# Optimization experiments

Hardware: AMD Instinct MI355X
Metric: run time of the kernel (lower is better)

## Reference

```python
"""Hybrid chunk-causal streaming-encoder block (DEPTH layers, parallel head groups).

Per layer:
  x = x + 1/2 * SwiGLU_1(RMSNorm(x))                      (macaron half-step FFN)
  h = RMSNorm(x); P = h @ W_in                              (one combined projection)
     P columns -> [pool group | GLA q | GLA k | GLA v | GLA out-gate | GLA low-rank forget gate]
     pool group : 4 channel groups, trailing causal means over 2/4/8/16 frames minus the token,
                  per-group linear map, per-channel scale
     GLA group  : 4 heads, gated linear attention with diagonal low-rank forget gate,
                  chunk-causal over chunks of CHUNK frames, per-head RMSNorm, swish output gate
  x = x + concat(pool, gla) @ W_out                         (one output projection)
  x = x + CrossAttn(RMSNorm(x), RMSNorm(mem))               (4 heads, 256 memory tokens)
  x = x + 1/2 * SwiGLU_2(RMSNorm(x))
out = RMSNorm(x)

Inputs: x (BATCH, SEQ, D_MODEL) f32, mem (BATCH, MEM_LEN, D_MODEL) f32, per-layer weights stacked on a
leading DEPTH axis. Output: (BATCH, SEQ, D_MODEL).
"""
import jax, jax.numpy as jnp
from jax import lax

D_MODEL = 2048
BATCH = 2
SEQ = 8192
DEPTH = 1

CHUNK = 64
MEM_LEN = 256
D_MIX = D_MODEL
D_POOL = D_MIX // 2
POOL_WINDOWS = (2, 4, 8, 16)
N_POOL_GROUPS = len(POOL_WINDOWS)
POOL_GROUP = D_POOL // N_POOL_GROUPS
D_GLA = D_MIX - D_POOL
GLA_HEADS = 4
GLA_DV = D_GLA // GLA_HEADS
GLA_DK = GLA_DV // 2
D_GLA_K = GLA_HEADS * GLA_DK
GLA_GATE_RANK = 16
GLA_GATE_TEMP = 16.0
XATTN_HEADS = 4
XATTN_HEAD_DIM = D_MODEL // XATTN_HEADS
D_FF = ((8 * D_MODEL // 3 + 255) // 256) * 256
RMS_EPS = 1e-6
IN_SPLITS = (D_POOL,
             D_POOL + D_GLA_K,
             D_POOL + 2 * D_GLA_K,
             D_POOL + 2 * D_GLA_K + D_GLA,
             D_POOL + 2 * D_GLA_K + 2 * D_GLA)
IN_COLS = D_POOL + 2 * D_GLA_K + 2 * D_GLA + GLA_GATE_RANK


def rms_norm(x, gain):
    xf = x.astype(jnp.float32)
    y = xf * lax.rsqrt(jnp.mean(xf * xf, axis=-1, keepdims=True) + RMS_EPS)
    return (y * gain.astype(jnp.float32)).astype(x.dtype)


def swiglu(h, w_gate, w_up, w_down):
    return (jax.nn.silu(h @ w_gate) * (h @ w_up)) @ w_down


def pool_mixer(u, pool_w, pool_scale):
    """u: (B, S, D_POOL). Trailing causal mean (cumulative-sum form) minus token, per group."""
    b, s, _ = u.shape
    uf = u.astype(jnp.float32).reshape(b, s, N_POOL_GROUPS, POOL_GROUP)
    cs = jnp.cumsum(uf, axis=1)
    count = jnp.arange(1, s + 1, dtype=jnp.float32)
    diffs = []
    for g, w in enumerate(POOL_WINDOWS):
        cs_g = cs[:, :, g]
        lagged = jnp.pad(cs_g, ((0, 0), (w, 0), (0, 0)))[:, :s]
        mean = (cs_g - lagged) / jnp.minimum(count, float(w))[None, :, None]
        diffs.append(mean - uf[:, :, g])
    d = jnp.stack(diffs, axis=2).astype(u.dtype)
    y = jnp.einsum('bsgc,gcd->bsgd', d, pool_w)
    return y.reshape(b, s, D_POOL) * pool_scale


def gla_mixer(q, k, v, g, a_lr, w_a2, b_a, head_norm):
    """Chunk-causal gated linear attention.
    q, k: (B, S, D_GLA_K); v, g: (B, S, D_GLA); a_lr: (B, S, GLA_GATE_RANK).
    State after chunk c: S_c = diag(Gamma_c) S_{c-1} + sum_{j in c} (k_j * prod_{j<i<=end} a_i) v_j^T.
    Every frame of chunk c reads S_c (its whole chunk plus all earlier chunks).
    """
    b, s, _ = q.shape
    nc = s // CHUNK
    dt = v.dtype
    log_a = jax.nn.log_sigmoid((a_lr @ w_a2 + b_a).astype(jnp.float32)) / GLA_GATE_TEMP

    def chunks(t, d):
        return t.astype(jnp.float32).reshape(b, nc, CHUNK, GLA_HEADS, d)

    qc = chunks(q, GLA_DK) * (GLA_DK ** -0.5)
    kc = chunks(k, GLA_DK)
    vc = chunks(v, GLA_DV)
    cum = jnp.cumsum(chunks(log_a, GLA_DK), axis=2)
    b_end = cum[:, :, -1:]
    k_dec = kc * jnp.exp(b_end - cum)
    q_dec = qc * jnp.exp(b_end)
    scores = jnp.einsum('bnihk,bnjhk->bnhij', qc, k_dec)
    o_intra = jnp.einsum('bnhij,bnjhv->bnihv', scores, vc)

    def step(state, xs):
        q_c, k_c, v_c, decay_c = xs
        o = jnp.einsum('bihk,bhkv->bihv', q_c, state)
        state = decay_c[..., None] * state + jnp.einsum('bjhk,bjhv->bhkv', k_c, v_c)
        return state, o

    xs = (jnp.moveaxis(q_dec, 1, 0), jnp.moveaxis(k_dec, 1, 0),
          jnp.moveaxis(vc, 1, 0), jnp.moveaxis(jnp.exp(b_end[:, :, 0]), 1, 0))
    s0 = jnp.zeros((b, GLA_HEADS, GLA_DK, GLA_DV), jnp.float32)
    _, o_inter = lax.scan(step, s0, xs)
    o = o_intra + jnp.moveaxis(o_inter, 0, 1)
    o = o * lax.rsqrt(jnp.mean(o * o, axis=-1, keepdims=True) + RMS_EPS)
    o = o.reshape(b, s, D_GLA) * head_norm.astype(jnp.float32)
    return o.astype(dt) * jax.nn.silu(g)


def mem_cross_attention(h, mem_h, w_q, w_kv, w_o):
    """h: (B, S, D), mem_h: (B, M, D) -> (B, S, D); full softmax over the M memory tokens."""
    b, s, _ = h.shape
    q = (h @ w_q).reshape(b, s, XATTN_HEADS, XATTN_HEAD_DIM)
    kv = (mem_h @ w_kv).reshape(b, mem_h.shape[1], 2, XATTN_HEADS, XATTN_HEAD_DIM)
    k, v = kv[:, :, 0], kv[:, :, 1]
    logits = jnp.einsum('bshd,bmhd->bhsm', q, k).astype(jnp.float32) * (XATTN_HEAD_DIM ** -0.5)
    p = jax.nn.softmax(logits, axis=-1).astype(v.dtype)
    o = jnp.einsum('bhsm,bmhd->bshd', p, v).reshape(b, s, D_MODEL)
    return o @ w_o


def setup_inputs(seed: int = 0) -> dict:
    key = jax.random.key(seed)
    ks = jax.random.split(key, 32)

    def dense(k, shape, fan_in):
        return jax.random.normal(k, shape, jnp.float32) * (fan_in ** -0.5)

    def gain(k, shape):
        return 1.0 + 0.02 * jax.random.normal(k, shape, jnp.float32)

    L = DEPTH
    return {
        "x": jax.random.normal(ks[0], (BATCH, SEQ, D_MODEL), jnp.float32),
        "mem": jax.random.normal(ks[1], (BATCH, MEM_LEN, D_MODEL), jnp.float32),
        "ffn1_norm": gain(ks[2], (L, D_MODEL)),
        "ffn1_w_gate": dense(ks[3], (L, D_MODEL, D_FF), D_MODEL),
        "ffn1_w_up": dense(ks[4], (L, D_MODEL, D_FF), D_MODEL),
        "ffn1_w_down": dense(ks[5], (L, D_FF, D_MODEL), D_FF),
        "mix_norm": gain(ks[6], (L, D_MODEL)),
        "w_in": dense(ks[7], (L, D_MODEL, IN_COLS), D_MODEL),
        "pool_w": dense(ks[8], (L, N_POOL_GROUPS, POOL_GROUP, POOL_GROUP), POOL_GROUP),
        "pool_scale": 1.0 + 0.1 * jax.random.normal(ks[9], (L, D_POOL), jnp.float32),
        "gla_w_a2": dense(ks[10], (L, GLA_GATE_RANK, D_GLA_K), GLA_GATE_RANK),
        "gla_b_a": 0.1 * jax.random.normal(ks[11], (L, D_GLA_K), jnp.float32),
        "gla_head_norm": gain(ks[12], (L, D_GLA)),
        "w_out": dense(ks[13], (L, D_MIX, D_MODEL), D_MIX),
        "xattn_norm": gain(ks[14], (L, D_MODEL)),
        "mem_norm": gain(ks[15], (L, D_MODEL)),
        "xattn_w_q": dense(ks[16], (L, D_MODEL, D_MODEL), D_MODEL),
        "xattn_w_kv": dense(ks[17], (L, D_MODEL, 2 * D_MODEL), D_MODEL),
        "xattn_w_o": dense(ks[18], (L, D_MODEL, D_MODEL), D_MODEL),
        "ffn2_norm": gain(ks[19], (L, D_MODEL)),
        "ffn2_w_gate": dense(ks[20], (L, D_MODEL, D_FF), D_MODEL),
        "ffn2_w_up": dense(ks[21], (L, D_MODEL, D_FF), D_MODEL),
        "ffn2_w_down": dense(ks[22], (L, D_FF, D_MODEL), D_FF),
        "final_norm": gain(ks[23], (D_MODEL,)),
    }


def reference(x, mem, ffn1_norm, ffn1_w_gate, ffn1_w_up, ffn1_w_down, mix_norm, w_in,
              pool_w, pool_scale, gla_w_a2, gla_b_a, gla_head_norm, w_out,
              xattn_norm, mem_norm, xattn_w_q, xattn_w_kv, xattn_w_o,
              ffn2_norm, ffn2_w_gate, ffn2_w_up, ffn2_w_down, final_norm):
    for l in range(DEPTH):
        x = x + 0.5 * swiglu(rms_norm(x, ffn1_norm[l]), ffn1_w_gate[l], ffn1_w_up[l], ffn1_w_down[l])
        h = rms_norm(x, mix_norm[l])
        proj = h @ w_in[l]
        u, q, k, v, g, a_lr = jnp.split(proj, list(IN_SPLITS), axis=-1)
        y_pool = pool_mixer(u, pool_w[l], pool_scale[l])
        y_gla = gla_mixer(q, k, v, g, a_lr, gla_w_a2[l], gla_b_a[l], gla_head_norm[l])
        x = x + jnp.concatenate([y_pool, y_gla], axis=-1) @ w_out[l]
        x = x + mem_cross_attention(rms_norm(x, xattn_norm[l]), rms_norm(mem, mem_norm[l]),
                                    xattn_w_q[l], xattn_w_kv[l], xattn_w_o[l])
        x = x + 0.5 * swiglu(rms_norm(x, ffn2_norm[l]), ffn2_w_gate[l], ffn2_w_up[l], ffn2_w_down[l])
    return rms_norm(x, final_norm)
```

## Files before the change

kernel.hip:

```cpp
#include <hip/hip_runtime.h>
#include <hip/hip_cooperative_groups.h>
#include <cstdio>
#include <cstdint>
namespace cg = cooperative_groups;

#define LAS __attribute__((address_space(3)))
typedef unsigned short bf16_t;
typedef short bf16x8 __attribute__((ext_vector_type(8)));
typedef float f32x4 __attribute__((ext_vector_type(4)));
typedef float f32x2 __attribute__((ext_vector_type(2)));
typedef unsigned u32x4 __attribute__((ext_vector_type(4)));
typedef unsigned u32x2 __attribute__((ext_vector_type(2)));

constexpr int T = 16384, D = 2048, FF = 5632, SEQ = 8192, MEMT = 512;
constexpr int NWG = 256, NTHR = 512;
constexpr float EPS = 1e-6f;

constexpr size_t WS_BAR   = 0;
constexpr size_t WS_SS    = 16384;
constexpr size_t WS_ALR   = WS_SS + 4ull * T * 32 * 4;
constexpr size_t WS_BEND  = WS_ALR + (size_t)T * 16 * 4;
constexpr size_t WS_MEMH  = WS_BEND + 1024ull * 128 * 4;
constexpr size_t WS_MEMK  = WS_MEMH + (size_t)MEMT * D * 2;
constexpr size_t WS_MEMVT = WS_MEMK + (size_t)MEMT * D * 2;
constexpr size_t WS_W1GU  = WS_MEMVT + (size_t)MEMT * D * 2;
constexpr size_t WS_W1D   = WS_W1GU + 2ull * FF * D * 2;
constexpr size_t WS_W2GU  = WS_W1D + (size_t)FF * D * 2;
constexpr size_t WS_W2D   = WS_W2GU + 2ull * FF * D * 2;
constexpr size_t WS_WIN   = WS_W2D + (size_t)FF * D * 2;
constexpr size_t WS_WA    = WS_WIN + 4096ull * D * 2;
constexpr size_t WS_POOLW = WS_WA + 16ull * D * 2;
constexpr size_t WS_WOUT  = WS_POOLW + 4ull * 256 * 256 * 2;
constexpr size_t WS_WQ    = WS_WOUT + (size_t)D * D * 2;
constexpr size_t WS_WKV   = WS_WQ + (size_t)D * D * 2;
constexpr size_t WS_WO    = WS_WKV + 2ull * D * D * 2;
constexpr size_t WS_H     = WS_WO + (size_t)D * D * 2;
constexpr size_t WS_ACT   = WS_H + (size_t)T * D * 2;
constexpr size_t WS_MIX   = WS_ACT + (size_t)T * FF * 2;
constexpr size_t WS_END   = WS_MIX + (size_t)T * D * 2;
constexpr size_t ACT_KT   = (size_t)T * 4096 * 2;
constexpr size_t ACT_VT   = ACT_KT + 1024ull * 8192 * 2;
constexpr size_t ACT_PATT = (size_t)T * D * 2;
constexpr size_t ACT_WQK  = ACT_KT;
constexpr size_t ACT_VWOT = ACT_WQK + 2ull * 1024 * D * 2;

constexpr int LDS_BYTES = 139264;

typedef __bf16 bf16x2_t __attribute__((ext_vector_type(2)));
__device__ __forceinline__ unsigned cvt_pk_bf16(float lo, float hi) { const f32x2 v = {lo, hi}; const bf16x2_t r = __builtin_convertvector(v, bf16x2_t); return __builtin_bit_cast(unsigned, r); }
__device__ __forceinline__ u32x4 pair16(u32x2 a, u32x2 b) {
    const auto rx = __builtin_amdgcn_permlane16_swap(a.x, b.x, false, false); const auto ry = __builtin_amdgcn_permlane16_swap(a.y, b.y, false, false);
    return (u32x4){rx[0], ry[0], rx[1], ry[1]};
}
__device__ __forceinline__ float bf_lo(unsigned w) { return __uint_as_float(w << 16); }
__device__ __forceinline__ float bf_hi(unsigned w) { return __uint_as_float(w & 0xffff0000u); }
__device__ __forceinline__ float silu_f(float g) { return g * __builtin_amdgcn_rcpf(1.0f + __builtin_amdgcn_exp2f(-1.44269504f * g)); }
__device__ __forceinline__ float rstd_of(const float* ss, int row) {
    const f32x4* q = (const f32x4*)(ss + (size_t)row * 32); float s = 0.f;
#pragma unroll
    for (int j = 0; j < 8; ++j) { const f32x4 v = q[j]; s += (v[0] + v[1]) + (v[2] + v[3]); }
    return rsqrtf(s * (1.0f / 2048.0f) + EPS); }

namespace pg8 {
constexpr int BM = 256, BK = 64, HALF = 128, HTB = HALF * BK * 2, STAGE_BYTES = 8 * HTB, NXCD = 8, WGM = 8;
__device__ __forceinline__ int lds_byte(int r, int c) { const int st = (r >> 4) * 2 + (c >> 5), rr = r & 15, cc = c & 31, ob = rr * 64 + cc * 2; return st * 1024 + (ob ^ (((ob >> 9) & 1) << 5)); }
__device__ __forceinline__ void stage_rc(int b, int& R, int& C) { const int st = b / 1024, sb = b % 1024, swz = sb ^ (((sb >> 9) & 1) << 5); R = (st >> 1) * 16 + swz / 64; C = (st & 1) * 32 + (swz % 64) / 2; }
__device__ __forceinline__ int perm32(int rho) { const int n = rho >> 4, i = rho & 15; return 8 * (i >> 2) + 4 * n + (i & 3); }

struct Unit { int pm, pn, z; const char* a; const char* b; size_t o; int r0, c0; };

struct StdOrder {
    int nM, nN, nwg, G, c, wgm; const char* A; const char* B; size_t ta, tb, bbatch;
// ... 81 lines not shown
        cur = nxt; cA = nA; cB = nB; ++ui;
        if constexpr (ALIGN_EPI) { if (wr == 1) PG8_BAR; }
    }
    PG8_WAIT_V(0);
    if constexpr (!ALIGN_EPI) { if (wr == 0) PG8_BAR; }
    PG8_BAR;
    if constexpr (Epi::AFTER_DRAIN) { E.fused(acc, cur, wr, wc, fr, fq, lds, wid, lane); }
#undef PG8_SA
#undef PG8_SB
#undef PG8_STAGE
#undef PG8_LDA
#undef PG8_LDB
#undef PG8_MMA
#undef PG8_WAIT_V
#undef PG8_WAIT_L
#undef PG8_BAR
#undef PG8_SCHED
}

typedef f32x4 Acc[2][2][4][2];

struct EpiSwiglu {
    static constexpr bool AFTER_DRAIN = false;
    bf16_t* O; const float* ss;
    __device__ __forceinline__ void operator()(const Acc& acc, const Unit& u, int wr, int wc, int fr, int fq) const {
        const int row0 = u.pm * BM + wr * 64 + fr, col0 = u.pn * 128 + wc * 32 + 8 * fq;
#pragma unroll
        for (int ai = 0; ai < 2; ++ai)
#pragma unroll
            for (int m = 0; m < 4; ++m) { const int row = row0 + ai * HALF + m * 16; const float rs = ss ? rstd_of(ss, row) : 1.0f;
                const f32x4 g0 = acc[ai][0][m][0] * rs, g1 = acc[ai][0][m][1] * rs, u0 = acc[ai][1][m][0] * rs, u1 = acc[ai][1][m][1] * rs;
                u32x4 w; w.x = cvt_pk_bf16(silu_f(g0[0]) * u0[0], silu_f(g0[1]) * u0[1]); w.y = cvt_pk_bf16(silu_f(g0[2]) * u0[2], silu_f(g0[3]) * u0[3]);
                w.z = cvt_pk_bf16(silu_f(g1[0]) * u1[0], silu_f(g1[1]) * u1[1]); w.w = cvt_pk_bf16(silu_f(g1[2]) * u1[2], silu_f(g1[3]) * u1[3]);
                __builtin_nontemporal_store(w, (u32x4*)(O + ((size_t)(col0 >> 6) * T + row) * 64 + (col0 & 63))); }
    }
};
struct EpiResid {
    static constexpr bool AFTER_DRAIN = false;
    const float* xin; float* xout; bf16_t* xg; const float* gain; float* ss; float alpha;
    __device__ __forceinline__ void operator()(const Acc& acc, const Unit& u, int wr, int wc, int fr, int fq) const {
        const int row0 = u.pm * BM + wr * 64 + fr, col0 = u.pn * BM + wc * 32 + 8 * fq;
        f32x4 gv[2][2];
#pragma unroll
        for (int bj = 0; bj < 2; ++bj)
#pragma unroll
            for (int n = 0; n < 2; ++n) gv[bj][n] = xg ? *(const f32x4*)(gain + col0 + bj * HALF + 4 * n) : (f32x4){0.f, 0.f, 0.f, 0.f};
#pragma unroll
        for (int ai = 0; ai < 2; ++ai)
#pragma unroll
            for (int m = 0; m < 4; ++m) { const int row = row0 + ai * HALF + m * 16; const size_t off = (size_t)row * D + col0; float s = 0.f;
#pragma unroll
                for (int bj = 0; bj < 2; ++bj) {
                    const f32x4 x0 = *(const f32x4*)(xin + off + bj * HALF), x1 = *(const f32x4*)(xin + off + bj * HALF + 4);
                    const f32x4 y0 = x0 + acc[ai][bj][m][0] * alpha, y1 = x1 + acc[ai][bj][m][1] * alpha;
                    if (xout) { __builtin_nontemporal_store(y0, (f32x4*)(xout + off + bj * HALF)); __builtin_nontemporal_store(y1, (f32x4*)(xout + off + bj * HALF + 4)); }
                    s += (y0[0] * y0[0] + y0[1] * y0[1]) + (y0[2] * y0[2] + y0[3] * y0[3]) + (y1[0] * y1[0] + y1[1] * y1[1]) + (y1[2] * y1[2] + y1[3] * y1[3]);
                    if (xg) { const f32x4 a = y0 * gv[bj][0], b = y1 * gv[bj][1]; u32x4 w; w.x = cvt_pk_bf16(a[0], a[1]); w.y = cvt_pk_bf16(a[2], a[3]); w.z = cvt_pk_bf16(b[0], b[1]); w.w = cvt_pk_bf16(b[2], b[3]);
                        const int cx = col0 + bj * HALF; *(u32x4*)(xg + ((size_t)(cx >> 6) * T + row) * 64 + (cx & 63)) = w; } }
                s += __shfl_xor(s, 16); s += __shfl_xor(s, 32);
                if (fq == 0) ss[(size_t)row * 32 + u.pn * 4 + wc] = s;
                asm volatile("" ::: "memory"); }
    }
};
__device__ __forceinline__ void store_nat(const Acc& acc, bf16_t* base, size_t ldc, int row0, int col0, const float* ss) {
#pragma unroll
    for (int ai = 0; ai < 2; ++ai)
#pragma unroll
        for (int m = 0; m < 4; ++m) { const int row = row0 + ai * HALF + m * 16; const float rs = ss ? rstd_of(ss, row) : 1.0f;
#pragma unroll
            for (int bj = 0; bj < 2; ++bj) { const f32x4 a = acc[ai][bj][m][0] * rs, b = acc[ai][bj][m][1] * rs; u32x4 w; w.x = cvt_pk_bf16(a[0], a[1]); w.y = cvt_pk_bf16(a[2], a[3]); w.z = cvt_pk_bf16(b[0], b[1]); w.w = cvt_pk_bf16(b[2], b[3]);
                *(u32x4*)(base + (size_t)row * ldc + col0 + bj * HALF) = w; } }
}
struct EpiWin {
    static constexpr bool AFTER_DRAIN = false;
    bf16_t* P; bf16_t* KT; bf16_t* VT; const float* ss;
    __device__ __forceinline__ void operator()(const Acc& acc, const Unit& u, int wr, int wc, int fr, int fq) const {
        const int row0 = u.pm * BM + wr * 64 + fr;
        if (u.pn < 6 || u.pn >= 12) { store_nat(acc, P, 4096, row0, u.pn * BM + wc * 32 + 8 * fq, ss); return; }
        const bool isk = u.pn < 8;
#pragma unroll
        for (int ai = 0; ai < 2; ++ai) { const int chunk = u.pm * 4 + ai * 2 + wr;
#pragma unroll
            for (int m = 0; m < 4; ++m) { const int row = row0 + ai * HALF + m * 16; const float rs = rstd_of(ss, row); const int i = m * 16 + fr;
#pragma unroll
                for (int bj = 0; bj < 2; ++bj)
#pragma unroll
                    for (int n = 0; n < 2; ++n) { const f32x4 a = acc[ai][bj][m][n] * rs; const int c = bj * HALF + wc * 32 + 8 * fq + 4 * n;
                        bf16_t* dst;
                        if (isk) { const int kf = (u.pn - 6) * 256 + c; dst = KT + ((size_t)(chunk * 4 + (kf >> 7)) * 8192 + (size_t)(kf & 127) * 64 + i); }
                        else { dst = VT + ((size_t)(chunk * 4 + (u.pn - 8)) * 16384 + (size_t)c * 64 + i); }
                        const unsigned p0 = cvt_pk_bf16(a[0], a[1]), p1 = cvt_pk_bf16(a[2], a[3]);
// ... 93 lines not shown
};
}

struct Params {
    const float *x, *mem, *ffn1_norm, *ffn1_wg, *ffn1_wu, *ffn1_wd, *mix_norm, *w_in, *pool_w, *pool_scale, *gla_w_a2, *gla_b_a, *gla_head_norm, *w_out,
        *xattn_norm, *mem_norm, *wq, *wkv, *wo, *ffn2_norm, *ffn2_wg, *ffn2_wu, *ffn2_wd, *final_norm;
    float* out; unsigned char* ws;
};

__device__ __forceinline__ float wave_sum(float v) {
#pragma unroll
    for (int o = 1; o < 64; o <<= 1) v += __shfl_xor(v, o);
    return v;
}

__device__ __forceinline__ void conv_item(const float* W, int K, int ld, int nblk, bf16_t* WT, int mode, LAS float* scr, int item, int lane, int tiledNR = 0) {
    const int kb = item / nblk, nb = item - kb * nblk, k0 = 64 * kb, n0 = 64 * nb;
    const float* src = W + (size_t)k0 * ld + n0 + lane;
    float tv[64];
#pragma unroll
    for (int kk = 0; kk < 64; ++kk) tv[kk] = __builtin_nontemporal_load(src + (size_t)kk * ld);
#pragma unroll
    for (int kk = 0; kk < 64; ++kk) scr[kk * 65 + lane] = tv[kk];
    asm volatile("s_waitcnt lgkmcnt(0)" ::: "memory");
    const int c = lane & 7;
    const int rbase = (mode == 0) ? n0 : ((n0 >> 7) * 256 + (n0 & 127) + (mode == 2 ? 128 : 0));
#pragma unroll
    for (int j = 0; j < 8; ++j) { const int n = (lane >> 3) + 8 * j; const LAS float* s = scr + (8 * c) * 65 + n;
        u32x4 o; o.x = cvt_pk_bf16(s[0], s[65]); o.y = cvt_pk_bf16(s[2 * 65], s[3 * 65]); o.z = cvt_pk_bf16(s[4 * 65], s[5 * 65]); o.w = cvt_pk_bf16(s[6 * 65], s[7 * 65]);
        if (tiledNR) *(u32x4*)(WT + ((size_t)(k0 >> 6) * tiledNR + rbase + n) * 64 + 8 * c) = o; else *(u32x4*)(WT + (size_t)(rbase + n) * K + k0 + 8 * c) = o; }
    asm volatile("s_waitcnt lgkmcnt(0)" ::: "memory");
}
template <bool TILED>
__device__ __forceinline__ void rms_row_to_bf16(const float* xrow, const float* gain, bf16_t* obase, int m, int lane) {
    f32x4 v[8]; float s = 0.f;
#pragma unroll
    for (int j = 0; j < 8; ++j) { v[j] = *(const f32x4*)(xrow + 4 * lane + 256 * j); s += (v[j][0] * v[j][0] + v[j][1] * v[j][1]) + (v[j][2] * v[j][2] + v[j][3] * v[j][3]); }
    const float rs = rsqrtf(wave_sum(s) * (1.0f / 2048.0f) + EPS);
#pragma unroll
    for (int j = 0; j < 8; ++j) { const f32x4 g = *(const f32x4*)(gain + 4 * lane + 256 * j); const f32x4 y = v[j] * g * rs; u32x2 w; w.x = cvt_pk_bf16(y[0], y[1]); w.y = cvt_pk_bf16(y[2], y[3]);
        const int c = 4 * lane + 256 * j;
        if (TILED) *(u32x2*)(obase + ((size_t)(c >> 6) * T + m) * 64 + (c & 63)) = w; else *(u32x2*)(obase + (size_t)m * D + c) = w; }
}

template <int W>
__device__ __forceinline__ void pool_elem(const bf16_t* PN, const float* pscale, bf16_t* MIX, int tA, int tB, bool hasB, int c) {
    const int tt[2] = {tA, hasB ? tB : tA};
    u32x4 cj[2][W]; int cnt[2];
#pragma unroll
    for (int q = 0; q < 2; ++q) { const int spos = tt[q] & (SEQ - 1); cnt[q] = (spos + 1 < W) ? spos + 1 : W; const char* up = (const char*)(PN + (size_t)tt[q] * 4096 + c);
#pragma unroll
        for (int j = 0; j < W; ++j) { const unsigned jj = (j < cnt[q]) ? (unsigned)j : 0u; cj[q][j] = *(const u32x4*)(up - jj * 8192u); } }
    const f32x4 p0 = *(const f32x4*)(pscale + c), p1 = *(const f32x4*)(pscale + c + 4);
#pragma unroll
    for (int q = 0; q < 2; ++q) { const float inv = 1.0f / (float)cnt[q];
        float s[8] = {0.f, 0.f, 0.f, 0.f, 0.f, 0.f, 0.f, 0.f};
#pragma unroll
        for (int j = 0; j < W; ++j) { const float m = (j < cnt[q]) ? 1.0f : 0.0f; const u32x4 v = cj[q][j];
            s[0] += m * bf_lo(v.x); s[1] += m * bf_hi(v.x); s[2] += m * bf_lo(v.y); s[3] += m * bf_hi(v.y);
            s[4] += m * bf_lo(v.z); s[5] += m * bf_hi(v.z); s[6] += m * bf_lo(v.w); s[7] += m * bf_hi(v.w); }
        const u32x4 z0 = cj[q][0];
        u32x4 w; w.x = cvt_pk_bf16((s[0] * inv - bf_lo(z0.x)) * p0[0], (s[1] * inv - bf_hi(z0.x)) * p0[1]); w.y = cvt_pk_bf16((s[2] * inv - bf_lo(z0.y)) * p0[2], (s[3] * inv - bf_hi(z0.y)) * p0[3]);
        w.z = cvt_pk_bf16((s[4] * inv - bf_lo(z0.z)) * p1[0], (s[5] * inv - bf_hi(z0.z)) * p1[1]); w.w = cvt_pk_bf16((s[6] * inv - bf_lo(z0.w)) * p1[2], (s[7] * inv - bf_hi(z0.w)) * p1[3]);
        if (q == 0 || hasB) *(u32x4*)(MIX + ((size_t)(c >> 6) * T + tt[q]) * 64 + (c & 63)) = w; }
}

#define XB_TMO      128
#define XB_XCNT(j)  (256  + 64 * (j))
#define XB_XSUB(j)  (1280 + 64 * (j))
#define XB_XGEN(j)  (2304 + 64 * (j))
#define XB_TOP      3328
// ... 53 lines not shown
            asm volatile("s_waitcnt vmcnt(0)" ::: "memory");
        } else {
            XB_SPIN(xb_ld(&bar[XB_XGEN(b.x)]) == gen, bar);
            __builtin_amdgcn_fence(__ATOMIC_ACQUIRE, "agent");
            asm volatile("s_waitcnt vmcnt(0)" ::: "memory");
        }
    }
    __syncthreads();
}

#define GRID_SYNC() xcd_barrier(xbar)
__global__ void __launch_bounds__(NTHR, 2) fwd_megakernel(Params p) {
    extern __shared__ __attribute__((aligned(16))) unsigned char lds_raw[];
    LAS unsigned char* lds = (LAS unsigned char*)lds_raw;
    cg::grid_group grid = cg::this_grid();
    const int tid = threadIdx.x, lane = tid & 63, wave = __builtin_amdgcn_readfirstlane(tid >> 6), fr = lane & 15, fq = lane >> 4;
    const int bx = blockIdx.x, G = gridDim.x;
    const int gw = bx * 8 + wave, NGW = G * 8;
    const size_t gtid = (size_t)bx * NTHR + tid, NGT = (size_t)G * NTHR;
    unsigned char* ws = p.ws;
    volatile LAS unsigned* xst = (volatile LAS unsigned*)(lds + 133120);
    if (tid < 2) xst[tid] = 0u;
    __syncthreads();
    XcdBarrier xbar = xcd_barrier_post((unsigned*)(ws + WS_BAR), xst);
    if (p.ws == nullptr) grid.sync();
    float* SS = (float*)(ws + WS_SS); float* ALR = (float*)(ws + WS_ALR); float* BEND = (float*)(ws + WS_BEND);
    bf16_t* MEMH = (bf16_t*)(ws + WS_MEMH); bf16_t* MEMK = (bf16_t*)(ws + WS_MEMK); bf16_t* MEMVT = (bf16_t*)(ws + WS_MEMVT);
    bf16_t* W1GU = (bf16_t*)(ws + WS_W1GU); bf16_t* W1D = (bf16_t*)(ws + WS_W1D); bf16_t* W2GU = (bf16_t*)(ws + WS_W2GU); bf16_t* W2D = (bf16_t*)(ws + WS_W2D);
    bf16_t* WIN = (bf16_t*)(ws + WS_WIN); bf16_t* WA = (bf16_t*)(ws + WS_WA); bf16_t* POOLW = (bf16_t*)(ws + WS_POOLW); bf16_t* WOUT = (bf16_t*)(ws + WS_WOUT);
    bf16_t* WQ = (bf16_t*)(ws + WS_WQ); bf16_t* WKV = (bf16_t*)(ws + WS_WKV); bf16_t* WO = (bf16_t*)(ws + WS_WO);
    bf16_t* H = (bf16_t*)(ws + WS_H); bf16_t* ACT = (bf16_t*)(ws + WS_ACT); bf16_t* MIX = (bf16_t*)(ws + WS_MIX);
    bf16_t* PN = ACT; bf16_t* KT = (bf16_t*)(ws + WS_ACT + ACT_KT); bf16_t* VT = (bf16_t*)(ws + WS_ACT + ACT_VT);
    bf16_t* PATT = (bf16_t*)(ws + WS_ACT + ACT_PATT); bf16_t* WQK = (bf16_t*)(ws + WS_ACT + ACT_WQK); bf16_t* VWOT = (bf16_t*)(ws + WS_ACT + ACT_VWOT);
    bf16_t* KV = H;

    {
        LAS float* scr = (LAS float*)(lds + wave * 16640);
        constexpr int I_FF = (D / 64) * (FF / 64);
        constexpr int I_IN = (D / 64) * (4096 / 64);
        constexpr int I_DD = (D / 64) * (D / 64);
        constexpr int I_INR = (D / 64) * (3072 / 64);
        constexpr int NITEMS = 6 * I_FF + I_INR + 64 + I_DD * 2 + I_IN;
        for (int it = gw; it < NITEMS; it += NGW) {
            int r = it;
            if (r < I_FF) { conv_item(p.ffn1_wg, D, FF, FF / 64, W1GU, 1, scr, r, lane, 2 * FF); continue; } r -= I_FF;
            if (r < I_FF) { conv_item(p.ffn1_wu, D, FF, FF / 64, W1GU, 2, scr, r, lane, 2 * FF); continue; } r -= I_FF;
            if (r < I_FF) { conv_item(p.ffn1_wd, FF, D, D / 64, W1D, 0, scr, r, lane, D); continue; } r -= I_FF;
            if (r < I_FF) { conv_item(p.ffn2_wg, D, FF, FF / 64, W2GU, 1, scr, r, lane, 2 * FF); continue; } r -= I_FF;
            if (r < I_FF) { conv_item(p.ffn2_wu, D, FF, FF / 64, W2GU, 2, scr, r, lane, 2 * FF); continue; } r -= I_FF;
            if (r < I_FF) { conv_item(p.ffn2_wd, FF, D, D / 64, W2D, 0, scr, r, lane, D); continue; } r -= I_FF;
            if (r < I_INR) { conv_item(p.w_in + 1024, D, 4112, 3072 / 64, WIN + (size_t)1024 * 64, 0, scr, r, lane, 4096); continue; } r -= I_INR;
            if (r < 64) { const int g = r >> 4; conv_item(p.pool_w + (size_t)g * 65536, 256, 256, 4, POOLW + (size_t)g * 65536, 0, scr, r & 15, lane); continue; } r -= 64;
            if (r < I_DD) { conv_item(p.w_out, D, D, D / 64, WOUT, 0, scr, r, lane, D); continue; } r -= I_DD;
            if (r < I_DD) { conv_item(p.wo, D, D, D / 64, WO, 0, scr, r, lane); continue; } r -= I_DD;
            conv_item(p.wkv, D, 4096, 4096 / 64, WKV, 0, scr, r, lane);
        }
        for (size_t i = gtid; i < (size_t)D * D / 8; i += NGT) { const f32x4 a = ((const f32x4*)p.wq)[2 * i], b = ((const f32x4*)p.wq)[2 * i + 1];
            u32x4 w; w.x = cvt_pk_bf16(a[0], a[1]); w.y = cvt_pk_bf16(a[2], a[3]); w.z = cvt_pk_bf16(b[0], b[1]); w.w = cvt_pk_bf16(b[2], b[3]); ((u32x4*)WQ)[i] = w; }
        for (size_t i = gtid; i < (size_t)D * 1024 / 8; i += NGT) { const size_t kd = i >> 7, c = (i & 127) * 8; const float* src = p.w_in + kd * 4112 + c;
            const f32x4 a = *(const f32x4*)src, b = *(const f32x4*)(src + 4);
            u32x4 w; w.x = cvt_pk_bf16(a[0], a[1]); w.y = cvt_pk_bf16(a[2], a[3]); w.z = cvt_pk_bf16(b[0], b[1]); w.w = cvt_pk_bf16(b[2], b[3]); ((u32x4*)MIX)[i] = w; }
        for (size_t i = gtid; i < 32768; i += NGT) { const int k = (int)(i >> 4), r = (int)(i & 15); WA[r * D + k] = (bf16_t)cvt_pk_bf16(p.w_in[(size_t)k * 4112 + 4096 + r], 0.f); }
        for (int m = gw; m < T + MEMT; m += NGW) {
            if (m < T) rms_row_to_bf16<true>(p.x + (size_t)m * D, p.ffn1_norm, H, m, lane);
            else rms_row_to_bf16<false>(p.mem + (size_t)(m - T) * D, p.mem_norm, MEMH, m - T, lane);
        }
    }
    GRID_SYNC();
    { pg8::StdOrder S; S.init(T, 2 * FF, G, bx, H, 64, W1GU, 64); pg8::EpiSwiglu E{ACT, nullptr}; pg8::gemm_phase<true>(lds, 64, 64, D, S, E, (size_t)T * 64 * 2, (size_t)2 * FF * 64 * 2); }
    GRID_SYNC();
    { pg8::StdOrder S; S.init(T, D, G, bx, ACT, 64, W1D, 64); S.wgm = 4; pg8::EpiResid E{p.x, p.out, H, p.mix_norm, SS, 0.5f}; pg8::gemm_phase<true>(lds, 64, 64, FF, S, E, (size_t)T * 64 * 2, (size_t)D * 64 * 2); }
    { pg8::WinFoldOrder S{bx, (const char*)POOLW, (const char*)MIX}; pg8::EpiTile E{WIN, (size_t)4096}; pg8::gemm_phase<true>(lds, 256, 1024, 256, S, E); }
    GRID_SYNC();
    {
        { pg8::StdOrder S; S.init(T, 4096, G, bx, H, 64, WIN, 64); pg8::EpiWin E{PN, KT, VT, SS}; pg8::gemm_phase<true>(lds, 64, 64, D, S, E, (size_t)T * 64 * 2, (size_t)4096 * 64 * 2); }
        {
            const int tb = wave & 3, kh = wave >> 2; const int tok = bx * 64 + tb * 16 + fr;
            const bf16_t* ap = H + ((size_t)(kh * 16) * T + tok) * 64 + fq * 8; const bf16_t* wp = WA + (size_t)fr * D + kh * 1024 + fq * 8;
            f32x4 acc = {0.f, 0.f, 0.f, 0.f};
#pragma unroll 8
            for (int ks = 0; ks < 32; ++ks) { const bf16x8 wf = *(const bf16x8*)(wp + ks * 32), af = *(const bf16x8*)(ap + (size_t)(ks >> 1) * T * 64 + (ks & 1) * 32); acc = __builtin_amdgcn_mfma_f32_16x16x32_bf16(wf, af, acc, 0, 0, 0); }
            LAS f32x4* ex = (LAS f32x4*)lds;
            if (kh == 1) ex[tb * 64 + lane] = acc;
            __syncthreads();
            if (kh == 0) { const f32x4 o = (acc + ex[tb * 64 + lane]) * rstd_of(SS, tok); *(f32x4*)(ALR + (size_t)tok * 16 + 4 * fq) = o; }
        }
    }
    GRID_SYNC();
    constexpr int GA = 224;
    if (bx >= GA) { pg8::MemKVOrder S{bx - GA, (const char*)MEMH, (const char*)WKV}; pg8::EpiMemKV E{MEMK, MEMVT}; pg8::gemm_phase<true>(lds, D, D, D, S, E); }
    else {
        LAS float* alr_s = (LAS float*)lds; LAS float* w2_s = (LAS float*)(lds + 4096); LAS float* ba_s = (LAS float*)(lds + 12288); LAS float* gsum = (LAS float*)(lds + 12800);
        LAS bf16_t* KD = (LAS bf16_t*)(lds + 16384);
        {
            const int h = bx & 3; const int k = tid & 127, fg = tid >> 7;
            { const int idx = tid * 4, r = idx >> 7, kk = idx & 127; *(LAS f32x4*)(w2_s + idx) = *(const f32x4*)(p.gla_w_a2 + r * 512 + h * 128 + kk); }
            const float bk = p.gla_b_a[h * 128 + k];
            __syncthreads();
            float w[16];
#pragma unroll
            for (int r = 0; r < 16; ++r) w[r] = w2_s[r * 128 + k];
            f32x4 n_alr = {0.f, 0.f, 0.f, 0.f}; u32x4 n_k0, n_k1; bf16x8 n_vf[2][2];
#define GLA_A_PREFETCH(uu) do { if (tid < 256) n_alr = ((const f32x4*)(ALR + (size_t)((uu) >> 2) * 64 * 16))[tid]; \
                { const u32x4* kp_ = (const u32x4*)(KT + (size_t)(uu) * 8192 + (size_t)k * 64 + fg * 16); n_k0 = kp_[0]; n_k1 = kp_[1]; } \
// ... 77 lines not shown
        LAS float* exch = (LAS float*)lds;
        f32x4 hn[8];
#pragma unroll
        for (int vb = 0; vb < 8; ++vb) hn[vb] = *(const f32x4*)(p.gla_head_norm + (bx & 3) * 256 + (wave >> 2) * 128 + vb * 16 + 4 * fq);
        for (int u = bx; u < 1024; u += G) {
            const int h = u & 3, chunk = u >> 2; const int t0 = chunk * 64; const int tb = wave & 3, vh = wave >> 2; const int t = t0 + tb * 16 + fr;
            u32x2 gt[8];
#pragma unroll
            for (int vb = 0; vb < 8; ++vb) gt[vb] = *(const u32x2*)(PN + (size_t)t * 4096 + 3072 + h * 256 + vh * 128 + vb * 16 + 4 * fq);
            bf16x8 qf[4];
#pragma unroll
            for (int ks = 0; ks < 4; ++ks) qf[ks] = *(const bf16x8*)(PN + (size_t)t * 4096 + 1024 + h * 128 + ks * 32 + fq * 8);
            f32x4 acc[8]; float ssq = 0.f;
#pragma unroll
            for (int vb = 0; vb < 8; ++vb) { f32x4 a = {0.f, 0.f, 0.f, 0.f};
#pragma unroll
                for (int ks = 0; ks < 4; ++ks) { const bf16x8 sf = *(const bf16x8*)(KV + (size_t)u * 32768 + (size_t)((vh * 8 + vb) * 16 + fr) * 128 + ks * 32 + fq * 8); a = __builtin_amdgcn_mfma_f32_16x16x32_bf16(sf, qf[ks], a, 0, 0, 0); }
                a = a * 0.08838834764f; acc[vb] = a; ssq += (a[0] * a[0] + a[1] * a[1]) + (a[2] * a[2] + a[3] * a[3]); }
            ssq += __shfl_xor(ssq, 16); ssq += __shfl_xor(ssq, 32);
            if (fq == 0) exch[(vh * 4 + tb) * 16 + fr] = ssq;
            __syncthreads();
            const float tot = exch[tb * 16 + fr] + exch[(4 + tb) * 16 + fr]; const float rs = rsqrtf(tot * (1.0f / 256.0f) + EPS);
#pragma unroll
            for (int vp = 0; vp < 4; ++vp) { u32x2 w2[2];
#pragma unroll
                for (int vq = 0; vq < 2; ++vq) { const int vb = 2 * vp + vq; const u32x2 gw2 = gt[vb];
                    const f32x4 o = acc[vb] * rs * hn[vb]; w2[vq].x = cvt_pk_bf16(o[0] * silu_f(bf_lo(gw2.x)), o[1] * silu_f(bf_hi(gw2.x))); w2[vq].y = cvt_pk_bf16(o[2] * silu_f(bf_lo(gw2.y)), o[3] * silu_f(bf_hi(gw2.y))); }
                const int cm = 1024 + h * 256 + vh * 128 + vp * 32 + (fq & 1) * 16 + (fq >> 1) * 8;
                *(u32x4*)(MIX + ((size_t)(cm >> 6) * T + t) * 64 + (cm & 63)) = pair16(w2[0], w2[1]); }
            __syncthreads();
        }
    }
    GRID_SYNC();
    { pg8::StdOrder S; S.init(T, D, G, bx, MIX, 64, WOUT, 64); pg8::EpiResid E{p.out, p.out, H, p.xattn_norm, SS + 32 * T, 1.0f}; pg8::gemm_phase<true>(lds, 64, 64, D, S, E, (size_t)T * 64 * 2, (size_t)D * 64 * 2); }
    GRID_SYNC();
    { pg8::LogitOrder S{bx, (const char*)H, (const char*)WQK}; pg8::EpiSoftmax E{PATT, SS + 32 * T}; pg8::gemm_phase<false>(lds, 64, 64, D, S, E, (size_t)T * 64 * 2, (size_t)1024 * 64 * 2); }
    GRID_SYNC();
    { pg8::StdOrder S; S.init(T, D, G, bx, PATT, 64, VWOT, 64); S.bbatch = (size_t)D * 1024 * 2; pg8::EpiResid E{p.out, p.out, H, p.ffn2_norm, SS + 64 * T, 1.0f}; pg8::gemm_phase<true>(lds, 64, 64, 1024, S, E, (size_t)T * 64 * 2, (size_t)D * 64 * 2); }
    GRID_SYNC();
    { pg8::StdOrder S; S.init(T, 2 * FF, G, bx, H, 64, W2GU, 64); pg8::EpiSwiglu E{ACT, SS + 64 * T}; pg8::gemm_phase<true>(lds, 64, 64, D, S, E, (size_t)T * 64 * 2, (size_t)2 * FF * 64 * 2); }
    GRID_SYNC();
    { pg8::StdOrder S; S.init(T, D, G, bx, ACT, 64, W2D, 64); S.wgm = 4; pg8::EpiResid E{p.out, nullptr, H, p.final_norm, SS + 96 * T, 0.5f};   pg8::gemm_phase<true>(lds, 64, 64, FF, S, E, (size_t)T * 64 * 2, (size_t)D * 64 * 2); }
    GRID_SYNC();
    { int t14 = threadIdx.x; asm volatile("" : "+v"(t14)); const int l14 = t14 & 63, gw14 = blockIdx.x * 8 + (t14 >> 6);
      const float* ss3 = SS + 96 * T;
      for (int m = gw14; m < T; m += NGW) {
          const float part = (l14 < 32) ? ss3[(size_t)m * 32 + l14] : 0.f; const float rs = rsqrtf(wave_sum(part) * (1.0f / 2048.0f) + EPS);
#pragma unroll
          for (int j4 = 0; j4 < 4; ++j4) { const int col = (l14 + 64 * j4) * 8; const u32x4 w = *(const u32x4*)(H + ((size_t)(col >> 6) * T + m) * 64 + (col & 63));
              f32x4 a, b; a[0] = bf_lo(w.x) * rs; a[1] = bf_hi(w.x) * rs; a[2] = bf_lo(w.y) * rs; a[3] = bf_hi(w.y) * rs; b[0] = bf_lo(w.z) * rs; b[1] = bf_hi(w.z) * rs; b[2] = bf_lo(w.w) * rs; b[3] = bf_hi(w.w) * rs;
              *(f32x4*)(p.out + (size_t)m * D + col) = a; *(f32x4*)(p.out + (size_t)m * D + col + 4) = b; } } }
}

extern "C" void kernel_launch(void* const* d_in, const int* in_sizes, int n_in, void* d_out, int out_size, void* d_ws, size_t ws_size, hipStream_t stream) {
    static int grid = 0;
    if (grid == 0) {
        if (n_in != 24 || out_size != T * D || ws_size < WS_END) { fprintf(stderr, "kernel_launch: unexpected shapes n_in %d out %d ws %zu (need %zu)\n", n_in, out_size, ws_size, (size_t)WS_END); grid = -1; return; }
        int dev = 0, cus = 0, per_cu = 0;
        (void)hipGetDevice(&dev); (void)hipDeviceGetAttribute(&cus, hipDeviceAttributeMultiprocessorCount, dev);
        (void)hipFuncSetAttribute((const void*)fwd_megakernel, hipFuncAttributeMaxDynamicSharedMemorySize, LDS_BYTES);
        (void)hipOccupancyMaxActiveBlocksPerMultiprocessor(&per_cu, (const void*)fwd_megakernel, NTHR, LDS_BYTES);
        (void)hipGetLastError();
        grid = cus < NWG ? cus : NWG;
        if (per_cu < 1) fprintf(stderr, "kernel_launch: occupancy query says %d blocks/CU\n", per_cu);
    }
    if (grid < 0) return;
    if (hipMemsetAsync((char*)d_ws + WS_BAR, 0, 16384, stream) != hipSuccess) { fprintf(stderr, "kernel_launch: memset failed\n"); return; }
    Params p{};
    const float** pp = (const float**)&p;
    for (int i = 0; i < 24; ++i) pp[i] = (const float*)d_in[i];
    p.out = (float*)d_out; p.ws = (unsigned char*)d_ws;
    void* args[] = {&p};
    hipError_t e = hipLaunchCooperativeKernel((const void*)fwd_megakernel, dim3(grid), dim3(NTHR), args, LDS_BYTES, stream);
    if (e != hipSuccess) fprintf(stderr, "cooperative launch failed: %s (grid %d)\n", hipGetErrorString(e), grid);
}
// ... 1 lines not shown
```

Measured before the change: 3.012 ms.

## Carry residual stream as gained bf16 H instead of f32 x

The residual epilogues no longer read and write the f32 residual in the output buffer. They reconstruct x from the bf16 normalized-and-gained tile H by dividing out the previous gain (and, for the first block, the stored row rstd), add the GEMM result, and write the new gained bf16 back to H in place. This removes the f32 residual read and write traffic per residual GEMM. The cost is that the residual stream now carries bf16 precision, and division by the gains is numerically fragile if any gain is near zero. The swiglu store also drops its nontemporal hint, and the KV scratch moves into the output buffer.

```diff
diff --git a/kernel.hip b/kernel.hip
--- a/kernel.hip
+++ b/kernel.hip
@@ -37,7 +37,8 @@
 constexpr size_t WS_H     = WS_WO + (size_t)D * D * 2;
 constexpr size_t WS_ACT   = WS_H + (size_t)T * D * 2;
 constexpr size_t WS_MIX   = WS_ACT + (size_t)T * FF * 2;
-constexpr size_t WS_END   = WS_MIX + (size_t)T * D * 2;
+constexpr size_t WS_RS0   = WS_MIX + (size_t)T * D * 2;
+constexpr size_t WS_END   = WS_RS0 + (size_t)T * 4;
 constexpr size_t ACT_KT   = (size_t)T * 4096 * 2;
 constexpr size_t ACT_VT   = ACT_KT + 1024ull * 8192 * 2;
 constexpr size_t ACT_PATT = (size_t)T * D * 2;
@@ -185,31 +186,32 @@
                 const f32x4 g0 = acc[ai][0][m][0] * rs, g1 = acc[ai][0][m][1] * rs, u0 = acc[ai][1][m][0] * rs, u1 = acc[ai][1][m][1] * rs;
                 u32x4 w; w.x = cvt_pk_bf16(silu_f(g0[0]) * u0[0], silu_f(g0[1]) * u0[1]); w.y = cvt_pk_bf16(silu_f(g0[2]) * u0[2], silu_f(g0[3]) * u0[3]);
                 w.z = cvt_pk_bf16(silu_f(g1[0]) * u1[0], silu_f(g1[1]) * u1[1]); w.w = cvt_pk_bf16(silu_f(g1[2]) * u1[2], silu_f(g1[3]) * u1[3]);
-                __builtin_nontemporal_store(w, (u32x4*)(O + ((size_t)(col0 >> 6) * T + row) * 64 + (col0 & 63))); }
+                *(u32x4*)(O + ((size_t)(col0 >> 6) * T + row) * 64 + (col0 & 63)) = w; }
     }
 };
 struct EpiResid {
     static constexpr bool AFTER_DRAIN = false;
-    const float* xin; float* xout; bf16_t* xg; const float* gain; float* ss; float alpha;
+    bf16_t* xs; const float* gprev; const float* rsprev; const float* gain; float* ss; float alpha;
     __device__ __forceinline__ void operator()(const Acc& acc, const Unit& u, int wr, int wc, int fr, int fq) const {
         const int row0 = u.pm * BM + wr * 64 + fr, col0 = u.pn * BM + wc * 32 + 8 * fq;
-        f32x4 gv[2][2];
+        f32x4 gv[2][2], gi[2][2];
 #pragma unroll
         for (int bj = 0; bj < 2; ++bj)
 #pragma unroll
-            for (int n = 0; n < 2; ++n) gv[bj][n] = xg ? *(const f32x4*)(gain + col0 + bj * HALF + 4 * n) : (f32x4){0.f, 0.f, 0.f, 0.f};
+            for (int n = 0; n < 2; ++n) { gv[bj][n] = *(const f32x4*)(gain + col0 + bj * HALF + 4 * n); const f32x4 gp = *(const f32x4*)(gprev + col0 + bj * HALF + 4 * n);
+                gi[bj][n] = (f32x4){1.0f / gp[0], 1.0f / gp[1], 1.0f / gp[2], 1.0f / gp[3]}; }
 #pragma unroll
         for (int ai = 0; ai < 2; ++ai)
 #pragma unroll
-            for (int m = 0; m < 4; ++m) { const int row = row0 + ai * HALF + m * 16; const size_t off = (size_t)row * D + col0; float s = 0.f;
-#pragma unroll
-                for (int bj = 0; bj < 2; ++bj) {
-                    const f32x4 x0 = *(const f32x4*)(xin + off + bj * HALF), x1 = *(const f32x4*)(xin + off + bj * HALF + 4);
+            for (int m = 0; m < 4; ++m) { const int row = row0 + ai * HALF + m * 16; const float rinv = rsprev ? 1.0f / rsprev[row] : 1.0f; float s = 0.f;
+#pragma unroll
+                for (int bj = 0; bj < 2; ++bj) { const int cx = col0 + bj * HALF; bf16_t* px = xs + ((size_t)(cx >> 6) * T + row) * 64 + (cx & 63);
+                    const u32x4 pv = *(const u32x4*)px;
+                    const f32x4 x0 = (f32x4){bf_lo(pv.x), bf_hi(pv.x), bf_lo(pv.y), bf_hi(pv.y)} * gi[bj][0] * rinv, x1 = (f32x4){bf_lo(pv.z), bf_hi(pv.z), bf_lo(pv.w), bf_hi(pv.w)} * gi[bj][1] * rinv;
                     const f32x4 y0 = x0 + acc[ai][bj][m][0] * alpha, y1 = x1 + acc[ai][bj][m][1] * alpha;
-                    if (xout) { __builtin_nontemporal_store(y0, (f32x4*)(xout + off + bj * HALF)); __builtin_nontemporal_store(y1, (f32x4*)(xout + off + bj * HALF + 4)); }
                     s += (y0[0] * y0[0] + y0[1] * y0[1]) + (y0[2] * y0[2] + y0[3] * y0[3]) + (y1[0] * y1[0] + y1[1] * y1[1]) + (y1[2] * y1[2] + y1[3] * y1[3]);
-                    if (xg) { const f32x4 a = y0 * gv[bj][0], b = y1 * gv[bj][1]; u32x4 w; w.x = cvt_pk_bf16(a[0], a[1]); w.y = cvt_pk_bf16(a[2], a[3]); w.z = cvt_pk_bf16(b[0], b[1]); w.w = cvt_pk_bf16(b[2], b[3]);
-                        const int cx = col0 + bj * HALF; *(u32x4*)(xg + ((size_t)(cx >> 6) * T + row) * 64 + (cx & 63)) = w; } }
+                    const f32x4 a = y0 * gv[bj][0], b = y1 * gv[bj][1]; u32x4 w; w.x = cvt_pk_bf16(a[0], a[1]); w.y = cvt_pk_bf16(a[2], a[3]); w.z = cvt_pk_bf16(b[0], b[1]); w.w = cvt_pk_bf16(b[2], b[3]);
+                    *(u32x4*)px = w; }
                 s += __shfl_xor(s, 16); s += __shfl_xor(s, 32);
                 if (fq == 0) ss[(size_t)row * 32 + u.pn * 4 + wc] = s;
                 asm volatile("" ::: "memory"); }
@@ -369,11 +371,12 @@
     asm volatile("s_waitcnt lgkmcnt(0)" ::: "memory");
 }
 template <bool TILED>
-__device__ __forceinline__ void rms_row_to_bf16(const float* xrow, const float* gain, bf16_t* obase, int m, int lane) {
+__device__ __forceinline__ void rms_row_to_bf16(const float* xrow, const float* gain, bf16_t* obase, int m, int lane, float* rsout = nullptr) {
     f32x4 v[8]; float s = 0.f;
 #pragma unroll
     for (int j = 0; j < 8; ++j) { v[j] = *(const f32x4*)(xrow + 4 * lane + 256 * j); s += (v[j][0] * v[j][0] + v[j][1] * v[j][1]) + (v[j][2] * v[j][2] + v[j][3] * v[j][3]); }
     const float rs = rsqrtf(wave_sum(s) * (1.0f / 2048.0f) + EPS);
+    if (rsout && lane == 0) rsout[m] = rs;
 #pragma unroll
     for (int j = 0; j < 8; ++j) { const f32x4 g = *(const f32x4*)(gain + 4 * lane + 256 * j); const f32x4 y = v[j] * g * rs; u32x2 w; w.x = cvt_pk_bf16(y[0], y[1]); w.y = cvt_pk_bf16(y[2], y[3]);
         const int c = 4 * lane + 256 * j;
@@ -493,7 +496,8 @@
     bf16_t* H = (bf16_t*)(ws + WS_H); bf16_t* ACT = (bf16_t*)(ws + WS_ACT); bf16_t* MIX = (bf16_t*)(ws + WS_MIX);
     bf16_t* PN = ACT; bf16_t* KT = (bf16_t*)(ws + WS_ACT + ACT_KT); bf16_t* VT = (bf16_t*)(ws + WS_ACT + ACT_VT);
     bf16_t* PATT = (bf16_t*)(ws + WS_ACT + ACT_PATT); bf16_t* WQK = (bf16_t*)(ws + WS_ACT + ACT_WQK); bf16_t* VWOT = (bf16_t*)(ws + WS_ACT + ACT_VWOT);
-    bf16_t* KV = H;
+    bf16_t* KV = (bf16_t*)p.out;
+    float* RS0 = (float*)(ws + WS_RS0);
 
     {
         LAS float* scr = (LAS float*)(lds + wave * 16640);
@@ -523,14 +527,14 @@
             u32x4 w; w.x = cvt_pk_bf16(a[0], a[1]); w.y = cvt_pk_bf16(a[2], a[3]); w.z = cvt_pk_bf16(b[0], b[1]); w.w = cvt_pk_bf16(b[2], b[3]); ((u32x4*)MIX)[i] = w; }
         for (size_t i = gtid; i < 32768; i += NGT) { const int k = (int)(i >> 4), r = (int)(i & 15); WA[r * D + k] = (bf16_t)cvt_pk_bf16(p.w_in[(size_t)k * 4112 + 4096 + r], 0.f); }
         for (int m = gw; m < T + MEMT; m += NGW) {
-            if (m < T) rms_row_to_bf16<true>(p.x + (size_t)m * D, p.ffn1_norm, H, m, lane);
+            if (m < T) rms_row_to_bf16<true>(p.x + (size_t)m * D, p.ffn1_norm, H, m, lane, RS0);
             else rms_row_to_bf16<false>(p.mem + (size_t)(m - T) * D, p.mem_norm, MEMH, m - T, lane);
         }
     }
     GRID_SYNC();
     { pg8::StdOrder S; S.init(T, 2 * FF, G, bx, H, 64, W1GU, 64); pg8::EpiSwiglu E{ACT, nullptr}; pg8::gemm_phase<true>(lds, 64, 64, D, S, E, (size_t)T * 64 * 2, (size_t)2 * FF * 64 * 2); }
     GRID_SYNC();
-    { pg8::StdOrder S; S.init(T, D, G, bx, ACT, 64, W1D, 64); S.wgm = 4; pg8::EpiResid E{p.x, p.out, H, p.mix_norm, SS, 0.5f}; pg8::gemm_phase<true>(lds, 64, 64, FF, S, E, (size_t)T * 64 * 2, (size_t)D * 64 * 2); }
+    { pg8::StdOrder S; S.init(T, D, G, bx, ACT, 64, W1D, 64); S.wgm = 4; pg8::EpiResid E{H, p.ffn1_norm, RS0, p.mix_norm, SS, 0.5f}; pg8::gemm_phase<true>(lds, 64, 64, FF, S, E, (size_t)T * 64 * 2, (size_t)D * 64 * 2); }
     { pg8::WinFoldOrder S{bx, (const char*)POOLW, (const char*)MIX}; pg8::EpiTile E{WIN, (size_t)4096}; pg8::gemm_phase<true>(lds, 256, 1024, 256, S, E); }
     GRID_SYNC();
     {
@@ -674,15 +678,15 @@
         }
     }
     GRID_SYNC();
-    { pg8::StdOrder S; S.init(T, D, G, bx, MIX, 64, WOUT, 64); pg8::EpiResid E{p.out, p.out, H, p.xattn_norm, SS + 32 * T, 1.0f}; pg8::gemm_phase<true>(lds, 64, 64, D, S, E, (size_t)T * 64 * 2, (size_t)D * 64 * 2); }
+    { pg8::StdOrder S; S.init(T, D, G, bx, MIX, 64, WOUT, 64); pg8::EpiResid E{H, p.mix_norm, nullptr, p.xattn_norm, SS + 32 * T, 1.0f}; pg8::gemm_phase<true>(lds, 64, 64, D, S, E, (size_t)T * 64 * 2, (size_t)D * 64 * 2); }
     GRID_SYNC();
     { pg8::LogitOrder S{bx, (const char*)H, (const char*)WQK}; pg8::EpiSoftmax E{PATT, SS + 32 * T}; pg8::gemm_phase<false>(lds, 64, 64, D, S, E, (size_t)T * 64 * 2, (size_t)1024 * 64 * 2); }
     GRID_SYNC();
-    { pg8::StdOrder S; S.init(T, D, G, bx, PATT, 64, VWOT, 64); S.bbatch = (size_t)D * 1024 * 2; pg8::EpiResid E{p.out, p.out, H, p.ffn2_norm, SS + 64 * T, 1.0f}; pg8::gemm_phase<true>(lds, 64, 64, 1024, S, E, (size_t)T * 64 * 2, (size_t)D * 64 * 2); }
+    { pg8::StdOrder S; S.init(T, D, G, bx, PATT, 64, VWOT, 64); S.bbatch = (size_t)D * 1024 * 2; pg8::EpiResid E{H, p.xattn_norm, nullptr, p.ffn2_norm, SS + 64 * T, 1.0f}; pg8::gemm_phase<true>(lds, 64, 64, 1024, S, E, (size_t)T * 64 * 2, (size_t)D * 64 * 2); }
     GRID_SYNC();
     { pg8::StdOrder S; S.init(T, 2 * FF, G, bx, H, 64, W2GU, 64); pg8::EpiSwiglu E{ACT, SS + 64 * T}; pg8::gemm_phase<true>(lds, 64, 64, D, S, E, (size_t)T * 64 * 2, (size_t)2 * FF * 64 * 2); }
     GRID_SYNC();
-    { pg8::StdOrder S; S.init(T, D, G, bx, ACT, 64, W2D, 64); S.wgm = 4; pg8::EpiResid E{p.out, nullptr, H, p.final_norm, SS + 96 * T, 0.5f};   pg8::gemm_phase<true>(lds, 64, 64, FF, S, E, (size_t)T * 64 * 2, (size_t)D * 64 * 2); }
+    { pg8::StdOrder S; S.init(T, D, G, bx, ACT, 64, W2D, 64); S.wgm = 4; pg8::EpiResid E{H, p.ffn2_norm, nullptr, p.final_norm, SS + 96 * T, 0.5f};   pg8::gemm_phase<true>(lds, 64, 64, FF, S, E, (size_t)T * 64 * 2, (size_t)D * 64 * 2); }
     GRID_SYNC();
     { int t14 = threadIdx.x; asm volatile("" : "+v"(t14)); const int l14 = t14 & 63, gw14 = blockIdx.x * 8 + (t14 >> 6);
       const float* ss3 = SS + 96 * T;
```

After: 2.833 ms, median of 2. 1.06x faster.
